# Optimization experiments

Hardware: AMD Instinct MI355X
Metric: run time of the kernel (lower is better)

The kernel has to match this reference:

```python
import math
import jax, jax.numpy as jnp
from jax import lax

D_MODEL = 1024
BATCH = 16
SEQ = 256
DEPTH = 2
DEC_BATCH = 4
DEC_SEQ = 2048
PAST_LEN = 512

GRID_W = 64
N_EVEN = (DEPTH + 1) // 2
N_ODD = DEPTH // 2
MLSTM_HEADS = 4
MLSTM_WIDTH = D_MODEL // 2
MLSTM_HD = MLSTM_WIDTH // MLSTM_HEADS
MLSTM_CHUNK = 64
HYENA_WIDTH = D_MODEL // 2
N_BANDS = 16
FILTER_EMB = 2 * N_BANDS + 1
FILTER_HIDDEN = 64
DECAY_FAST = 0.3
DECAY_SLOW = 1.5
DECAY_TARGET = 1e-2
NA_HEADS = 16
NA_HD = D_MODEL // NA_HEADS
NA_KH = 8
NA_KW = 16
Q_BLOCK = 128
FF = 2816
CONV_W = 3
EPS = 1e-6
IN_AB = 4 * MLSTM_WIDTH + 4 * MLSTM_HEADS + 3 * HYENA_WIDTH


F32 = jnp.float32


def rmsnorm(x, g):
    x32 = x.astype(F32)
    y = x32 * lax.rsqrt(jnp.mean(x32 * x32, axis=-1, keepdims=True) + EPS)
    return (y * g.astype(F32)).astype(x.dtype)


def dwconv3(x, w):
    xp = jnp.pad(x, ((0, 0), (1, 1), (0, 0)))
    return xp[:, :-2] * w[0] + xp[:, 1:-1] * w[1] + xp[:, 2:] * w[2]


def adaln(cvec, w, b):
    mod = jax.nn.silu(cvec) @ w + b
    return jnp.split(mod[:, None, :], 6, axis=-1)


def mlstm_chunked(q, k, v, ig, lf, C0, n0, m0):
    B, H, L, d = q.shape
    nc = L // MLSTM_CHUNK

    def to_chunks(t):
        return jnp.moveaxis(t.reshape((B, H, nc, MLSTM_CHUNK) + t.shape[3:]), 2, 0)

    lower = jnp.tril(jnp.ones((MLSTM_CHUNK, MLSTM_CHUNK), dtype=bool))

    def step(carry, xs):
        C, n, m = carry
        qc, kc, vc, ic, fc = xs
        b = jnp.cumsum(fc, axis=-1)
        dmat = jnp.where(lower, b[..., :, None] - b[..., None, :] + ic[..., None, :], -jnp.inf)
        m_inter = b + m[..., None]
        m_t = jnp.maximum(m_inter, jnp.max(dmat, axis=-1))
        s = jnp.exp(dmat - m_t[..., None]) * jnp.einsum('bhtd,bhsd->bhts', qc, kc)
        sc = jnp.exp(m_inter - m_t)
        num = sc[..., None] * jnp.einsum('bhtd,bhde->bhte', qc, C) + jnp.einsum('bhts,bhse->bhte', s, vc)
        den = sc * jnp.einsum('bhtd,bhd->bht', qc, n) + jnp.sum(s, axis=-1)
        hc = num / jnp.maximum(jnp.abs(den), jnp.exp(-m_t))[..., None]
        b_end = b[..., -1]
        to_end = b_end[..., None] - b + ic
        m_new = jnp.maximum(b_end + m, jnp.max(to_end, axis=-1))
        w = jnp.exp(to_end - m_new[..., None])
        decay = jnp.exp(b_end + m - m_new)
        C_new = decay[..., None, None] * C + jnp.einsum('bhs,bhsd,bhse->bhde', w, kc, vc)
        n_new = decay[..., None] * n + jnp.einsum('bhs,bhsd->bhd', w, kc)
        return (C_new, n_new, m_new), hc

    xs = (to_chunks(q), to_chunks(k), to_chunks(v), to_chunks(ig), to_chunks(lf))
    (C, n, m), hs = lax.scan(step, (C0, n0, m0), xs)
    return jnp.moveaxis(hs, 0, 2).reshape(B, H, L, d), (C, n, m)


def mlstm_bidir(q, k, v, gates, state0):
    B, L, _ = q.shape

    def heads(t):
        return t.astype(F32).reshape(B, L, MLSTM_HEADS, MLSTM_HD).transpose(0, 2, 1, 3)

    qh, kh, vh = heads(q), heads(k) * (MLSTM_HD ** -0.5), heads(v)
    g = gates.astype(F32).transpose(0, 2, 1)
    i_f, f_f, i_b, f_b = jnp.split(g, 4, axis=1)
    C0, n0, m0 = state0[0].astype(F32), state0[1].astype(F32), state0[2].astype(F32)
    h_f, (Cf, nf, mf) = mlstm_chunked(qh, kh, vh, i_f, jax.nn.log_sigmoid(f_f), C0[:, 0], n0[:, 0], m0[:, 0])

    def flip(t):
        return jnp.flip(t, axis=2)

    h_b, (Cb, nb, mb) = mlstm_chunked(flip(qh), flip(kh), flip(vh), flip(i_b), flip(jax.nn.log_sigmoid(f_b)),
                                      C0[:, 1], n0[:, 1], m0[:, 1])
    h = h_f + flip(h_b)
    state = (jnp.stack([Cf, Cb], axis=1), jnp.stack([nf, nb], axis=1), jnp.stack([mf, mb], axis=1))
    return h, state


def hyena_filters(L, w1, b1, w2, b2, w3, freq):
    t = jnp.linspace(0.0, 1.0, L, dtype=F32)[:, None]
    wpos = 2.0 * math.pi * jnp.arange(L, dtype=F32)[:, None] / L
    bands = jnp.linspace(1e-4, N_BANDS - 1, N_BANDS, dtype=F32)[None, :]
    z = jnp.concatenate([t, jnp.cos(bands * wpos), -jnp.sin(bands * wpos)], axis=-1)
    fr = freq.astype(F32)
    hdn = jnp.sin(fr * (z @ w1.astype(F32) + b1.astype(F32)))
    hdn = jnp.sin(fr * (hdn @ w2.astype(F32) + b2.astype(F32)))
    filt = hdn @ w3.astype(F32)
    max_decay = math.log(DECAY_TARGET) / DECAY_FAST
    min_decay = math.log(DECAY_TARGET) / DECAY_SLOW
    deltas = jnp.abs(jnp.linspace(min_decay, max_decay, HYENA_WIDTH, dtype=F32))
    decay = jnp.exp(-t * jnp.concatenate([deltas, deltas])[None, :])
    filt = filt * decay
    return filt[:, :HYENA_WIDTH], filt[:, HYENA_WIDTH:]


def long_conv_bidir(u, h_past, h_future):
    B, L, C = u.shape
    two_sided = jnp.concatenate([h_past, jnp.zeros((1, C), F32), h_future[1:][::-1]], axis=0)
    U = jnp.fft.rfft(u, n=2 * L, axis=1)
    K = jnp.fft.rfft(two_sided, axis=0)
    return jnp.fft.irfft(U * K[None], n=2 * L, axis=1)[:, :L]


def mixer_ab(h, state0, w_in, b_gates, w_conv_qk, g_head, w_conv_hy, w_f1, b_f1, w_f2, b_f2, w_f3, freq,
             hy_bias, w_out):
    B, L, _ = h.shape
    MW = MLSTM_WIDTH
    proj = h @ w_in
    qk_raw = proj[..., :2 * MW]
    v_m = proj[..., 2 * MW:3 * MW]
    o_pre = proj[..., 3 * MW:4 * MW]
    gates = proj[..., 4 * MW:4 * MW + 4 * MLSTM_HEADS] + b_gates
    hy = proj[..., 4 * MW + 4 * MLSTM_HEADS:]
    qk = jax.nn.silu(dwconv3(qk_raw, w_conv_qk))
    hm, state = mlstm_bidir(qk[..., :MW], qk[..., MW:], v_m, gates, state0)
    hm = hm * lax.rsqrt(jnp.mean(hm * hm, axis=-1, keepdims=True) + EPS)
    hm = hm.transpose(0, 2, 1, 3).reshape(B, L, MW) * g_head.astype(F32)
    y_m = (hm * jax.nn.sigmoid(o_pre.astype(F32))).astype(h.dtype)
    hy = dwconv3(hy, w_conv_hy)
    v_h, x1, x2 = jnp.split(hy, 3, axis=-1)
    u = (x1 * v_h).astype(F32)
    h_past, h_future = hyena_filters(L, w_f1, b_f1, w_f2, b_f2, w_f3, freq)
    y_h = x2.astype(F32) * (long_conv_bidir(u, h_past, h_future) + hy_bias.astype(F32) * u)
    out = jnp.concatenate([y_m, y_h.astype(h.dtype)], axis=-1) @ w_out
    return out, (state[0].astype(h.dtype), state[1].astype(h.dtype), state[2].astype(h.dtype))


def na_heads(t):
    B, L, _ = t.shape
    return t.reshape(B, L, NA_HEADS, NA_HD).transpose(0, 2, 1, 3)


def dense_attention(q, k, v):
    B, H, L, d = q.shape
    nb = L // Q_BLOCK
    qb = jnp.moveaxis(q.reshape(B, H, nb, Q_BLOCK, d), 2, 0)

    def block(qi):
        s = jnp.einsum('bhqd,bhkd->bhqk', qi, k).astype(F32) * (d ** -0.5)
        p = jax.nn.softmax(s, axis=-1)
        return jnp.einsum('bhqk,bhkd->bhqd', p.astype(v.dtype), v)

    o = lax.map(block, qb)
    return jnp.moveaxis(o, 0, 2).reshape(B, H, L, d)


def mixer_c_context(h, w_in, w_out):
    B, L, _ = h.shape
    q, k, v = jnp.split(h @ w_in, 3, axis=-1)
    q, k, v = na_heads(q), na_heads(k), na_heads(v)
    o = dense_attention(q, k, v)
    return o.transpose(0, 2, 1, 3).reshape(B, L, D_MODEL) @ w_out, k, v


def na_attention(q, k, v, k_ctx, v_ctx, rpb):
    B, H, L, d = q.shape
    R = L // GRID_W
    kh = min(NA_KH, R)
    rows = jnp.arange(R)
    cols = jnp.arange(GRID_W)
    r_start = jnp.clip(rows - kh // 2, 0, R - kh)
    key_rows = r_start[:, None] + jnp.arange(kh)[None, :]
    c_start = jnp.clip(cols - NA_KW // 2, 0, GRID_W - NA_KW)
    col_mask = (cols[None, :] >= c_start[:, None]) & (cols[None, :] < c_start[:, None] + NA_KW)
    qg = q.reshape(B, H, R, GRID_W, d) * (d ** -0.5)
    kg = k.reshape(B, H, R, GRID_W, d)[:, :, key_rows]
    vg = v.reshape(B, H, R, GRID_W, d)[:, :, key_rows]
    s_loc = jnp.einsum('bhrqd,bhrjwd->bhrqjw', qg, kg).astype(F32)
    idx_r = key_rows - rows[:, None] + (NA_KH - 1)
    idx_c = jnp.clip(cols[None, :] - cols[:, None] + (NA_KW - 1), 0, 2 * NA_KW - 2)
    bias = rpb[:, idx_r[:, None, :, None], idx_c[None, :, None, :]]
    s_loc = jnp.where(col_mask[:, None, :], s_loc + bias.astype(F32)[None], -jnp.inf)
    s_ctx = jnp.einsum('bhrqd,bhnd->bhrqn', qg, k_ctx).astype(F32)
    n_loc = kh * GRID_W
    s = jnp.concatenate([s_loc.reshape(B, H, R, GRID_W, n_loc), s_ctx], axis=-1)
    p = jax.nn.softmax(s, axis=-1).astype(v.dtype)
    p_loc = p[..., :n_loc].reshape(B, H, R, GRID_W, kh, GRID_W)
    p_ctx = p[..., n_loc:]
    o = jnp.einsum('bhrqjw,bhrjwd->bhrqd', p_loc, vg) + jnp.einsum('bhrqn,bhnd->bhrqd', p_ctx, v_ctx)
    return o.reshape(B, H, L, d)


def mixer_c_latent(h, k_ctx, v_ctx, w_in, rpb, w_out):
    B, L, _ = h.shape
    q, k, v = jnp.split(h @ w_in, 3, axis=-1)
    o = na_attention(na_heads(q), na_heads(k), na_heads(v), k_ctx, v_ctx, rpb)
    return o.transpose(0, 2, 1, 3).reshape(B, L, D_MODEL) @ w_out


def conv_ffn(h, w_up, w_conv, w_down):
    a, g = jnp.split(h @ w_up, 2, axis=-1)
    return (jax.nn.gelu(dwconv3(a, w_conv)) * g) @ w_down


def setup_inputs(seed: int = 0) -> dict:
    key = jax.random.key(seed)
    ks = jax.random.split(key, 40)

    def nrm(i, shape, scale):
        return jax.random.normal(ks[i], shape, F32) * scale

    D = D_MODEL
    H = MLSTM_HEADS
    gate_noise = nrm(10, (N_EVEN, 4, H), 0.1)
    f_bias = jnp.linspace(3.0, 6.0, H, dtype=F32)[None, :]
    b_gates = jnp.concatenate([gate_noise[:, 0], gate_noise[:, 1] + f_bias,
                               gate_noise[:, 2], gate_noise[:, 3] + f_bias], axis=-1)
    return {
        'x_prompt': nrm(0, (BATCH, SEQ, D), 1.0),
# ... rest of the reference not shown
```

## Files before the change

kernel.hip:

```cpp
#include <hip/hip_runtime.h>
#include <cstdio>
#include <cstdint>
namespace pg8 {
#define PG8_LAS __attribute__((address_space(3)))
typedef unsigned short bf16_t;
typedef short bf16x8 __attribute__((ext_vector_type(8)));
typedef float f32x4 __attribute__((ext_vector_type(4)));
typedef unsigned u32x4 __attribute__((ext_vector_type(4)));
constexpr int BM = 256, BK = 64, HALF = 128, HTB = HALF * BK * 2  , STAGE_BYTES = 8 * HTB, NXCD = 8, WGM = 8;

__host__ __device__ __forceinline__ int lds_byte(int r, int c) { const int st = (r >> 4) * 2 + (c >> 5), rr = r & 15, cc = c & 31, ob = rr * 64 + cc * 2; return st * 1024 + (ob ^ (((ob >> 9) & 1) << 5)); }
__host__ __device__ __forceinline__ void stage_rc(int b, int& R, int& C) { const int st = b / 1024, sb = b % 1024, swz = sb ^ (((sb >> 9) & 1) << 5); R = (st >> 1) * 16 + swz / 64; C = (st & 1) * 32 + (swz % 64) / 2; }
__host__ __device__ __forceinline__ int perm32(int rho) { const int n = rho >> 4, i = rho & 15; return 8 * (i >> 2) + 4 * n + (i & 3); }

struct Unit { int pm, pn; };
struct Gemm { const bf16_t* A; const bf16_t* Bt; int M, N, K; };

struct StaticOrder {
    int nM, nN, nwg, G, c;
    __host__ __device__ void init(int M, int N, int G_, int c_) { nM = M / BM; nN = N / BM; nwg = nM * nN; G = G_; c = c_; }
    __host__ __device__ bool next(int i, Unit& u) const {
        const long L = (long)i * G + c; if (L >= nwg) return false;
        int wgid = (int)L; { const int q = nwg / NXCD, r = nwg % NXCD, xcd = wgid % NXCD, off = wgid / NXCD; wgid = (xcd < r ? xcd * (q + 1) : r * (q + 1) + (xcd - r) * q) + off; }
        const int nig = WGM * nN, gid = wgid / nig, fm = gid * WGM, gsz = (nM - fm) < WGM ? (nM - fm) : WGM;
        u.pm = fm + ((wgid % nig) % gsz); u.pn = (wgid % nig) / gsz; return true;
    }
    __device__ __forceinline__ void a_ready(const Unit&) const {}
    __device__ __forceinline__ void done(const Unit&) const {}
};

__device__ __forceinline__ unsigned cvt_pk_bf16(float lo, float hi) { unsigned r; asm volatile("v_cvt_pk_bf16_f32 %0, %1, %2" : "=v"(r) : "v"(lo), "v"(hi)); return r; }
typedef float f32x2 __attribute__((ext_vector_type(2)));
__device__ __forceinline__ f32x2 gelu_pk(f32x2 v) {
    const f32x2 av = __builtin_elementwise_abs(v), d = av * 0.2316418882f + 1.0f;
    f32x2 t; t.x = __builtin_amdgcn_rcpf(d.x); t.y = __builtin_amdgcn_rcpf(d.y);
    f32x2 q = t * 0.5307027145f + (-0.7265760135f); q = q * t + 0.7107068705f; q = q * t + (-0.142248368f); q = q * t + 0.127414796f; q = q * t;
// ... 59 lines not shown
        for (int bj = 0; bj < 2; ++bj)
#pragma unroll
            for (int n = 0; n < 2; ++n) gv[bj][n] = *(const f32x4*)(g + col0 + bj * HALF + 4 * n);
#pragma unroll
        for (int ai = 0; ai < 2; ++ai)
#pragma unroll
            for (int m = 0; m < 4; ++m) { bf16_t* rowp = Dl + (size_t)(row0 + ai * HALF + m * 16) * 1024 + col0;
#pragma unroll
                for (int bj = 0; bj < 2; ++bj) { const f32x4 v0 = acc[ai][bj][m][0] * gv[bj][0], v1 = acc[ai][bj][m][1] * gv[bj][1];
                    u32x4 w; w.x = pkbf(v0[0], v0[1]); w.y = pkbf(v0[2], v0[3]); w.z = pkbf(v1[0], v1[1]); w.w = pkbf(v1[2], v1[3]);
                    *(u32x4*)(rowp + bj * HALF) = w; } }
    }
};
struct EpiQKV {
    static constexpr bool PERM = true, AFTER_DRAIN = false;
    bf16_t* Q; size_t qkv_stride; float* outk; size_t kv_stride;
    __device__ __forceinline__ void operator()(const f32x4 (&acc)[2][2][4][2], const Unit& u, int wr, int wc, int fr, int fq) const {
        const int t = u.pn >> 2; const int colt = (u.pn & 3) * BM;
        bf16_t* base = Q + (size_t)t * qkv_stride; float* fo = outk + (size_t)(t == 2 ? 1 : 0) * kv_stride; const float sc = t == 0 ? 0.18033688011112042f : 1.0f;
        const int row0 = u.pm * BM + wr * 64 + fr, col0 = colt + wc * 32 + 8 * fq;
        const bool cache = (t != 0) && (u.pm < 16);
#pragma unroll
        for (int ai = 0; ai < 2; ++ai)
#pragma unroll
            for (int m = 0; m < 4; ++m) { const int row = row0 + ai * HALF + m * 16; bf16_t* rowp = base + (size_t)row * 1024 + col0;
#pragma unroll
                for (int bj = 0; bj < 2; ++bj) { const f32x4 v0 = acc[ai][bj][m][0] * sc, v1 = acc[ai][bj][m][1] * sc;
                    u32x4 w; w.x = pkbf(v0[0], v0[1]); w.y = pkbf(v0[2], v0[3]); w.z = pkbf(v1[0], v1[1]); w.w = pkbf(v1[2], v1[3]);
                    *(u32x4*)(rowp + bj * HALF) = w;
                    if (cache) { const int col = col0 + bj * HALF, hh = col >> 6, d = col & 63, b = row >> 8, tt = row & 255;
                        float* p = fo + ((size_t)((b * 16 + hh) * 256 + tt)) * 64 + d; *(f32x4*)p = v0; *(f32x4*)(p + 4) = v1; } } }
    }
};
template <int CTRL> __device__ __forceinline__ float dpp_mov(float old, float src) {
    return __builtin_bit_cast(float, __builtin_amdgcn_update_dpp(__builtin_bit_cast(int, old), __builtin_bit_cast(int, src), CTRL, 0xF, 0xF, false)); }
struct EpiFfn {
    static constexpr bool PERM = true, AFTER_DRAIN = false;
    bf16_t* act; const float* wconv; float* abnd; float* gbnd; PG8_LAS float* xch;
    __device__ __forceinline__ void operator()(const f32x4 (&acc)[2][2][4][2], const Unit& u, int wr, int wc, int fr, int fq) const {
        constexpr int FFW = 2816;
        const int cl = 32 * wc + 8 * fq, col8 = 128 * u.pn + cl;
        float w0[8], w1[8], w2[8];
        { const f32x4 a0 = *(const f32x4*)(wconv + col8), a1 = *(const f32x4*)(wconv + col8 + 4), b0 = *(const f32x4*)(wconv + FFW + col8), b1 = *(const f32x4*)(wconv + FFW + col8 + 4),
                      c0 = *(const f32x4*)(wconv + 2 * FFW + col8), c1 = *(const f32x4*)(wconv + 2 * FFW + col8 + 4);
#pragma unroll
          for (int i = 0; i < 4; ++i) { w0[i] = a0[i]; w0[4 + i] = a1[i]; w1[i] = b0[i]; w1[4 + i] = b1[i]; w2[i] = c0[i]; w2[4 + i] = c1[i]; } }
// ... 158 lines not shown
typedef float f32x4 __attribute__((ext_vector_type(4)));
typedef float f32x16 __attribute__((ext_vector_type(16)));
typedef short bf16x8 __attribute__((ext_vector_type(8)));
typedef unsigned u32x2 __attribute__((ext_vector_type(2)));
typedef unsigned u32x4 __attribute__((ext_vector_type(4)));
#define MFMA32(a, b, c) __builtin_amdgcn_mfma_f32_32x32x16_bf16((a), (b), (c), 0, 0, 0)

#ifndef MK_ONE_LAUNCH
#define MK_ONE_LAUNCH 1
#endif
namespace mk {
constexpr int NWAVES = 8, NTHR = 512;
constexpr int D = 1024, M = 12288, MPR = 4096;
constexpr int NPROJ = 3840, FF = 2816;
constexpr float EPS = 1e-6f;
constexpr int NPHASES = 20;
constexpr size_t OFF_C = 12582912, OFF_N = 14680064, OFF_MM = 14696448, OFF_K = 14696576, OFF_V = 18890880;
constexpr size_t MiB = 1u << 20;
constexpr size_t WS_CTL = 0, CTL_ZERO_BYTES = 1 * MiB;
constexpr size_t WS_MODP = 105 * MiB;
constexpr size_t WS_MODF = 5 * MiB;
constexpr size_t WS_GATES = 6 * MiB;
constexpr size_t WS_AS = 7 * MiB, WS_MS = 7 * MiB + 512 * 1024, WS_BS = 8 * MiB;
constexpr size_t WS_H2 = 10 * MiB;
constexpr size_t WS_NS = 9 * MiB;
constexpr size_t WS_R2048 = 12 * MiB;
constexpr size_t WS_R256 = 16 * MiB;
constexpr size_t WS_CK = 22 * MiB, WS_CV = 26 * MiB;
constexpr size_t WS_WAB = 30 * MiB, WS_WOAB = 38 * MiB, WS_WC = 40 * MiB, WS_WOC = 46 * MiB, WS_WUP = 48 * MiB, WS_WDN = 70 * MiB;
constexpr size_t WS_H = 81 * MiB;
constexpr size_t WS_BIG = 105 * MiB;
// ... 358 lines not shown
#pragma unroll
        for (int k = 0; k < 32; ++k) if (k < per) {
            float x = logsig_f(lf[k] + bf_);
#pragma unroll
            for (int o = 1; o < 64; o <<= 1) { const float n = __shfl_up(x, o); if (lane >= o) x += n; }
            const float b = cb_ + x, av = (iv[k] + bi) - b;
            float y = av;
#pragma unroll
            for (int o = 1; o < 64; o <<= 1) { const float n = __shfl_up(y, o); if (lane >= o) y = fmaxf(y, n); }
            const float Mv = fmaxf(cM, y);
            const int p = 64 * k + lane, t = dir ? L - 1 - p : p; const size_t o_ = (size_t)(base + t) * 8 + dir * 4 + h;
            aS[o_] = av; MSv[o_] = Mv; bS[o_] = b;
            cb_ = __shfl(b, 63); cM = __shfl(Mv, 63); }
    }
}
DI void ph_ffn_fix(const Args& a, int layer, int tid, int bid, int G) {
    const float* abnd = (const float*)(a.ws + WS_ABND); const float* gbnd = (const float*)(a.ws + WS_GBND); bf16* act = (bf16*)(a.ws + WS_FG); const float* w = a.in[I_WCFFN] + (size_t)layer * 3 * FF;
    for (int i = bid * NTHR + tid; i < 96 * FF; i += G * NTHR) { const int c = i % FF, rr = i / FF, pm = rr >> 1, which = rr & 1, row = pm * 256 + (which ? 255 : 0);
        int sbase, L; row_seq(row, sbase, L);
        float prev, cur, next;
        if (which == 0) { cur = abnd[(size_t)(pm * 4 + 0) * FF + c]; next = abnd[(size_t)(pm * 4 + 1) * FF + c]; prev = row > sbase ? abnd[(size_t)((pm - 1) * 4 + 3) * FF + c] : 0.f; }
        else { cur = abnd[(size_t)(pm * 4 + 3) * FF + c]; prev = abnd[(size_t)(pm * 4 + 2) * FF + c]; next = row < sbase + L - 1 ? abnd[(size_t)((pm + 1) * 4 + 0) * FF + c] : 0.f; }
        const float v = w[c] * prev + w[FF + c] * cur + w[2 * FF + c] * next;
        act[(size_t)row * FF + c] = (bf16)(pk2(gelu_tanh_f(v) * gbnd[(size_t)(pm * 2 + which) * FF + c], 0.f) & 0xffffu); }
}
template <int DK> DI void stage_k_rows(LAS bf16* Kst, const bf16* src, size_t ld, int tid) {
    constexpr int CPR = DK / 8;
#pragma unroll
    for (int c = tid; c < 64 * CPR; c += NTHR) { const int key = c / CPR, ch = c % CPR;
        const u32x4 v = *(const u32x4*)(src + (size_t)key * ld + ch * 8); *(LAS u32x4*)(Kst + key * (DK + 8) + ch * 8) = v; }
}
template <int DV> DI void stage_v_transposed(LAS bf16* Vst, const bf16* src, size_t ld, int tid) {
    constexpr int NCH = DV / 8;
#pragma unroll
    for (int c = tid; c < 64 * NCH; c += NTHR) { const int key = c & 63, ch = c >> 6;
        const u32x4 v = *(const u32x4*)(src + (size_t)key * ld + ch * 8); LAS bf16* d = Vst + (ch * 8) * 72 + key;
        d[0] = (bf16)(v.x & 0xffffu); d[72] = (bf16)(v.x >> 16); d[144] = (bf16)(v.y & 0xffffu); d[216] = (bf16)(v.y >> 16);
        d[288] = (bf16)(v.z & 0xffffu); d[360] = (bf16)(v.z >> 16); d[432] = (bf16)(v.w & 0xffffu); d[504] = (bf16)(v.w >> 16); }
}
// ... 79 lines not shown
            __syncthreads();
            const float sc = __expf(Mref - Mt);
            float dq = 0.f;
#pragma unroll
            for (int i = 0; i < 8; ++i) { float q[8]; const u32x4 qq = __builtin_bit_cast(u32x4, QF(i));
                unpack8(qq, q);
#pragma unroll
                for (int j = 0; j < 8; ++j) { dq += q[j] * n0s[16 * i + 8 * hh + j]; q[j] *= sc; }
                const bf16x8 Qs = __builtin_bit_cast(bf16x8, pack8(q));
#pragma unroll
                for (int eb = 0; eb < 4; ++eb) { const bf16x8 cf = *(const LAS bf16x8*)(C0t + (32 * eb + lt) * 136 + 16 * i + 8 * hh); O[eb] = MFMA32(cf, Qs, O[eb]); }
                asm volatile("" ::: "memory"); }
            den += sc * dq;
        }
        const int kt_lo = 4 * qt, kt_hi = 4 * qt + 3;
        u32x4 kreg[2], vreg[2];
#define ML_LOAD(kt_) do { const int kr0_ = base + 64 * (kt_); _Pragma("unroll") for (int i_ = 0; i_ < 2; ++i_) { const int c_ = tid + NTHR * i_; \
            kreg[i_] = *(const u32x4*)(KB + (size_t)(kr0_ + (c_ >> 4)) * 512 + h * 128 + (c_ & 15) * 8); \
            vreg[i_] = *(const u32x4*)(proj + (size_t)(kr0_ + (c_ & 63)) * NPROJ + 1024 + h * 128 + (c_ >> 6) * 8); } \
            } while (0)
        ML_LOAD(kt_lo);
#pragma unroll 1
        for (int kt = kt_lo; kt <= kt_hi; ++kt) {
            __syncthreads();
#pragma unroll
            for (int i_ = 0; i_ < 2; ++i_) { const int c_ = tid + NTHR * i_;
                *(LAS u32x4*)(Kst + (c_ >> 4) * 136 + (c_ & 15) * 8) = kreg[i_];
                LAS bf16* d = Vst + ((c_ >> 6) * 8) * 72 + (c_ & 63); const u32x4 v = vreg[i_];
                d[0] = (bf16)(v.x & 0xffffu); d[72] = (bf16)(v.x >> 16); d[144] = (bf16)(v.y & 0xffffu); d[216] = (bf16)(v.y >> 16);
                d[288] = (bf16)(v.z & 0xffffu); d[360] = (bf16)(v.z >> 16); d[432] = (bf16)(v.w & 0xffffu); d[504] = (bf16)(v.w >> 16); }
            if (tid < 64) aT[tid] = aS[(size_t)(base + 64 * kt + tid) * 8 + dir * 4 + h];
            if (kt < kt_hi) ML_LOAD(kt + 1);
            __syncthreads();
#pragma unroll 1
            for (int sub = 0; sub < 2; ++sub) {
                const int s0 = 64 * kt + 32 * sub;
                const bool skip = dir ? (s0 + 31 < q0) : (s0 > q0 + 31);
                if (!skip) {
                    f32x16 S;
#pragma unroll
                    for (int r = 0; r < 16; ++r) S[r] = 0.f;
#pragma unroll
                    for (int i = 0; i < 8; ++i) { const bf16x8 kf = *(const LAS bf16x8*)(Kst + (32 * sub + lt) * 136 + 16 * i + 8 * hh); S = MFMA32(kf, QF(i), S); }
                    const bool diag = (s0 == q0);
                    const int vlo = (diag && dir) ? lt : 0, vhi = (diag && !dir) ? lt : 31;
#pragma unroll
// ... 27 lines not shown
#pragma unroll
                for (int g = 0; g < 4; ++g) { const f32x4 v = *(const f32x4*)(hp + 32 * eb + 8 * g);
#pragma unroll
                    for (int j = 0; j < 4; ++j) { const float x = __builtin_fmaf(O[eb][4 * g + j], inv, v[j]); O[eb][4 * g + j] = x; ss = __builtin_fmaf(x, x, ss); }
                    asm volatile("" ::: "memory"); }
            ss += __shfl_xor(ss, 32);
            const float rs = rsqrtf(ss * (1.f / 128.f) + EPS);
            const float* gh = a.in[I_GMLSTM] + h * 128 + 4 * hh; const bf16* op = proj + (size_t)trow2 * NPROJ + 1536 + h * 128 + 4 * hh; bf16* yp = ycat + (size_t)trow2 * 1024 + h * 128 + 4 * hh;
#pragma unroll
            for (int eb = 0; eb < 4; ++eb)
#pragma unroll
                for (int g = 0; g < 4; ++g) { const int e = 32 * eb + 8 * g; const u32x2 ov = *(const u32x2*)(op + e); const f32x4 gv = *(const f32x4*)(gh + e);
                    const float o0 = __uint_as_float(ov.x << 16), o1 = __uint_as_float(ov.x & 0xffff0000u), o2 = __uint_as_float(ov.y << 16), o3 = __uint_as_float(ov.y & 0xffff0000u);
                    u32x2 w; w.x = pk2(O[eb][4 * g] * rs * gv[0] * sigm_f(o0), O[eb][4 * g + 1] * rs * gv[1] * sigm_f(o1));
                    w.y = pk2(O[eb][4 * g + 2] * rs * gv[2] * sigm_f(o2), O[eb][4 * g + 3] * rs * gv[3] * sigm_f(o3)); *(u32x2*)(yp + e) = w;
                    if (g & 1) asm volatile("" ::: "memory"); }
        }
    }
    __syncthreads();
#undef QF
}
DI void mlstm_state_unit(const Args& a, LAS unsigned char* lds, int seq, int h, int dir, int blk, int tid, int lane, int wave) {
    unsigned char* ws = a.ws;
    const bf16* KB = (const bf16*)(ws + WS_KB); const bf16* proj = (const bf16*)(ws + WS_PROJ);
    const float* aS = (const float*)(ws + WS_AS); const float* MSv = (const float*)(ws + WS_MS); const float* bS = (const float*)(ws + WS_BS);
    asm volatile("" : "+v"(lane), "+v"(tid));
    const bool isS = seq >= 16; const int base = (isS ? MPR + (seq - 16) * 2048 : seq * 256) + 256 * blk, lastrow = base + (dir ? 0 : 255);
    const float ML = MSv[(size_t)lastrow * 8 + dir * 4 + h], bL = bS[(size_t)lastrow * 8 + dir * 4 + h];
    LAS bf16* Kt = (LAS bf16*)lds;
    LAS bf16* Vst = (LAS bf16*)(lds + 18432);
    const int lt = lane & 31, hh = lane >> 5, db = wave >> 1, eb0 = 2 * (wave & 1);
// ... 107 lines not shown
    if (wave < 4) { const int bq = 4 * wave + (lt & 3), Ib = lt >> 2;
      const unsigned abase = sg * HY_CP + 2 * (256 + 8 + 8 * hh - i8), bbase = HY_UB + 2 * (bq * 776 + 256 + 32 * Ib + 8 * hh);
      const f32x16 acc = hy_mfma_loop(lds, abase, bbase, -7, 7);
#pragma unroll
      for (int r = 0; r < 16; ++r) { int t = 32 * Ib + (r & 3) + 8 * (r >> 2) + 4 * hh; asm volatile("" : "+v"(t));
          const float u = bf2f(Ub[bq * 776 + 256 + t]), x2 = bf2f(Xb[bq * 776 + 256 + t]);
          const float y = x2 * (acc[r] + hb * u); ycat[(size_t)(bq * 256 + t) * 1024] = (bf16)(pk2(y, 0.f) & 0xffffu); } }
    __syncthreads();
}
#ifndef MK_MB_S
#define MK_MB_S 1
#define MK_MB_P 1
#define MK_MA_H 1
#define MK_MA_S 1
#endif
constexpr int HY_A = 256;
DI void hyena_range(const Args& a, LAS unsigned char* lds, int c_lo, int c_hi, int widx, int nw, int tid, int lane, int wave) {
    if (c_hi - c_lo == 256 && nw % 64 == 0 && nw <= 256) { const int x = widx & 7, cnt = 256 / nw, c0 = c_lo + 64 * (x >> 1) + 32 * (x & 1) + (widx >> 3) * cnt;
        for (int c = 0; c < cnt; ++c) hyena_channel(a, lds, c0 + c, tid, lane, wave); }
    else for (int c = c_lo + widx; c < c_hi; c += nw) hyena_channel(a, lds, c, tid, lane, wave);
}
DI void ph_mixers_a(const Args& a, LAS unsigned char* lds, int tid, int lane, int wave, int bid, int G) {
    const int hyA = (G > 192) ? HY_A : 512;
    for (int rp = 0; rp < MK_MA_H; ++rp) hyena_range(a, lds, 0, hyA, bid, G, tid, lane, wave);
    for (int it = bid; it < 384; it += G) { const bool smp = it < 256; const int rr = smp ? it : it - 256;
        for (int rp = 0; rp < MK_MA_S; ++rp)
        mlstm_state_unit(a, lds, smp ? 16 + (rr >> 6) : (rr >> 3), smp ? (rr >> 4) & 3 : (rr >> 1) & 3, smp ? (rr >> 3) & 1 : rr & 1, smp ? rr & 7 : 0, tid, lane, wave); }
}
DI void ph_mixers_b(const Args& a, LAS unsigned char* lds, int tid, int lane, int wave, int bid, int G) {
    if (G > 192 && bid >= 192) hyena_range(a, lds, HY_A, 512, bid - 192, G - 192, tid, lane, wave);
    for (int it = bid; it < 192; it += G) { const bool smp = it < 128; const int rr = smp ? it : it - 128;
        for (int rp = 0; rp < (smp ? MK_MB_S : MK_MB_P); ++rp)
        mlstm_unit(a, lds, smp ? 16 + (rr >> 5) : (rr >> 2), smp ? (rr >> 3) & 3 : rr & 3, smp ? rr & 7 : 0, tid, lane, wave); }
}
DI void attn_unit(const Args& a, LAS unsigned char* lds, int kind, int b, int h, int blk, int tid, int lane, int wave) {
    unsigned char* ws = a.ws;
    const bf16* Q1 = (const bf16*)(ws + WS_Q1); const bf16* K1 = (const bf16*)(ws + WS_K1); const bf16* V1 = (const bf16*)(ws + WS_V1);
    const bf16* CK = (const bf16*)(ws + WS_CK); const bf16* CV = (const bf16*)(ws + WS_CV);
    bf16* obuf = (bf16*)(ws + WS_H);
    LAS bf16* Kst = (LAS bf16*)lds;
    LAS bf16* Vst = (LAS bf16*)(lds + 9216);
    LAS float* rpbs = (LAS float*)(lds + 18432);
    asm volatile("" : "+v"(lane), "+v"(tid));
    const int lt = lane & 31, hh = lane >> 5;
    int qrow, r = 0, qc = 0, nctx, nloc, kr_lo = 0, rs = 0, cs = 0;
// ... 84 lines not shown
        for (int g = 0; g < 4; ++g) { u32x2 w; w.x = pk2(O[eb][4 * g] * inv, O[eb][4 * g + 1] * inv); w.y = pk2(O[eb][4 * g + 2] * inv, O[eb][4 * g + 3] * inv);
            *(u32x2*)(op + 32 * eb + 8 * g + 4 * hh) = w; }
    __syncthreads();
#undef ATT_SRC
}
#ifndef MK_AT_N
#define MK_AT_N 1
#define MK_AT_C 1
#endif
DI void ph_attention(const Args& a, LAS unsigned char* lds, int tid, int lane, int wave, int bid, int G) {
    for (int it = bid; it < 768; it += G) {
        if (it < 512) { for (int rp = 0; rp < MK_AT_N; ++rp) attn_unit(a, lds, 1, it >> 7, (it >> 3) & 15, it & 7, tid, lane, wave); }
        else { const int r = it - 512; for (int rp = 0; rp < MK_AT_C; ++rp) attn_unit(a, lds, 0, r >> 4, r & 15, 0, tid, lane, wave); }
    }
}
__global__ void __launch_bounds__(NTHR, 2) mk_fwd(Args a) {
    extern __shared__ __attribute__((aligned(16))) unsigned char lds_raw[];
    LAS unsigned char* lds = (LAS unsigned char*)lds_raw;
    const int tid = threadIdx.x, lane = tid & 63, wave = __builtin_amdgcn_readfirstlane(tid >> 6), bid = blockIdx.x, G = gridDim.x;
    const int gw = bid * NWAVES + wave, NGW = G * NWAVES;
    unsigned char* ws = a.ws;
    for (int u = tid; u < (LDS_BYTES - LDSCTL_OFF) / 4; u += NTHR) ((LAS unsigned*)(lds + LDSCTL_OFF))[u] = 0u;
    __syncthreads();
    XcdBarrier bar; bar.bar = (unsigned*)(ws + WS_CTL) + CW_BAR; bar.x = 0; bar.st = nullptr;
    const bool multi = (a.ph_hi - a.ph_lo) > 1;
    if (multi) bar = xcd_barrier_post((unsigned*)(ws + WS_CTL) + CW_BAR, (volatile LAS unsigned*)(lds + MISC_OFF) + 8);
    float* out = a.out;
    float* modF = (float*)(ws + WS_MODF);
    bf16* hbuf = (bf16*)(ws + WS_H);
    bf16* dlt = (bf16*)(ws + WS_DL);
// ... 1 lines not shown
    const int lo = a.ph_lo, hi = a.ph_hi;
#ifndef MK_ONLY
#define MK_ONLY -1
#endif
#define IN(k) ((MK_ONLY < 0 || MK_ONLY == (k)) && lo <= (k) && (k) < hi)
#define SEAM(k) do { if ((k) + 1 < hi) xcd_barrier(bar); } while (0)
#ifndef MK_REPMASK
#define MK_REPMASK 0u
#endif
#define MK_REP(k) (((MK_REPMASK >> (k)) & 1u) ? 2 : 1)
#define PH(k, ...) if (IN(k)) { if (MK_REP(k) == 2) { __VA_ARGS__ xcd_barrier(bar); } { __VA_ARGS__ } SEAM(k); }
#define GEMM_UP(l) do { pg8::Gemm g{hbuf, (const bf16*)(ws + WS_WUP) + (size_t)(l) * 5632 * 1024, M, 2 * FF, D}; pg8::StaticOrder S; S.init(M, 2 * FF, G, bid); \
            pg8::EpiFfn E{(bf16*)(ws + WS_FG), a.in[I_WCFFN] + (size_t)(l) * 3 * FF, (float*)(ws + WS_ABND), (float*)(ws + WS_GBND), (LAS float*)(lds + XCH_OFF)}; \
            pg8::gemm_phase<pg8::EpiFfn, pg8::StaticOrder, true, true>(lds, g, S, E); } while (0)
#define GEMM_DOWN(l) do { pg8::Gemm g{(const bf16*)(ws + WS_FG), (const bf16*)(ws + WS_WDN) + (size_t)(l) * 1024 * FF, M, D, FF}; pg8::StaticOrder S; S.init(M, D, G, bid); \
            pg8::EpiDelta E{dlt, modF + (size_t)(l) * 5 * 6144 + 5 * 1024}; \
            pg8::gemm_phase<pg8::EpiDelta, pg8::StaticOrder, true, true>(lds, g, S, E); } while (0)
    PH(0, ph_prologue(a, lds, tid, lane, wave, bid, G);)
    PH(1, ph_modf_norm0(a, lds, tid, lane, wave, bid, G);)
    PH(2, pg8::Gemm g{hbuf, (const bf16*)(ws + WS_WAB), M, NPROJ, D}; pg8::StaticOrder S; S.init(M, NPROJ, G, bid);
            pg8::EpiProj E{(bf16*)(ws + WS_PROJ), NPROJ, (float*)(ws + WS_GATES), 8};
            pg8::gemm_phase<pg8::EpiProj, pg8::StaticOrder, true, true>(lds, g, S, E);)
    PH(3, ph_e1(a, lds, tid, gw, NGW, lane, wave, bid, G);)
    PH(4, ph_mixers_a(a, lds, tid, lane, wave, bid, G);)
    PH(5, ph_mixers_b(a, lds, tid, lane, wave, bid, G);)
    PH(6, pg8::Gemm g{hbuf, (const bf16*)(ws + WS_WOAB), M, D, D}; pg8::StaticOrder S; S.init(M, D, G, bid);
            pg8::EpiDelta E{dlt, modF + 2 * 1024};
            pg8::gemm_phase<pg8::EpiDelta, pg8::StaticOrder, true, true>(lds, g, S, E);
            { const int busy = (M / 256) * (D / 256); if (G > busy) { if (bid >= busy) bg_convert(a, lds, 1, bid - busy, G - busy, tid); } else bg_convert(a, lds, 1, bid, G, tid); })
    PH(7, ph_norm(a.in[I_XP], xsB, dlt, out, a.in[I_GFFN], modF, 3, 4, hbuf, gw, NGW, lane);)
    PH(8, GEMM_UP(0);)
    PH(9, ph_ffn_fix(a, 0, tid, bid, G);)
    PH(10, GEMM_DOWN(0); { const int busy = (M / 256) * (D / 256); if (G > busy) { if (bid >= busy) bg_convert(a, lds, 2, bid - busy, G - busy, tid); } else bg_convert(a, lds, 2, bid, G, tid); })
    PH(11, ph_norm(out, out, dlt, out, a.in[I_GMIX] + D, modF + 5 * 6144, 0, 1, hbuf, gw, NGW, lane);)
    PH(12, pg8::Gemm g{hbuf, (const bf16*)(ws + WS_WC), M, 3 * D, D}; pg8::StaticOrder S; S.init(M, 3 * D, G, bid);
            pg8::EpiQKV E{(bf16*)(ws + WS_Q1), (size_t)(WS_K1 - WS_Q1) / 2, out + OFF_K, (size_t)(OFF_V - OFF_K)};
            pg8::gemm_phase<pg8::EpiQKV, pg8::StaticOrder, true, true>(lds, g, S, E);
            { const int nt_ = (M / 256) * (3 * D / 256), full = nt_ % G; if (full > 0 && full < G) { if (bid >= full) bg_convert(a, lds, 3, bid - full, G - full, tid); } else bg_convert(a, lds, 3, bid, G, tid); })
    PH(13, ph_attention(a, lds, tid, lane, wave, bid, G);)
    PH(14, pg8::Gemm g{hbuf, (const bf16*)(ws + WS_WOC), M, D, D}; pg8::StaticOrder S; S.init(M, D, G, bid);
            pg8::EpiDelta E{dlt, modF + 5 * 6144 + 2 * 1024};
            pg8::gemm_phase<pg8::EpiDelta, pg8::StaticOrder, true, true>(lds, g, S, E);)
    PH(15, ph_norm(out, out, dlt, out, a.in[I_GFFN] + D, modF + 5 * 6144, 3, 4, hbuf, gw, NGW, lane);)
    PH(16, GEMM_UP(1);)
    PH(17, ph_ffn_fix(a, 1, tid, bid, G);)
    PH(18, GEMM_DOWN(1);)
    PH(19, ph_final_norm(out, dlt, a.in[I_GFIN], gw, NGW, lane);)
#undef IN
#undef SEAM
}
}

extern "C" void kernel_launch(void* const* d_in, const int* in_sizes, int n_in, void* d_out, int out_size, void* d_ws, size_t ws_size, hipStream_t stream) {
    using namespace mk;
    static int grid = 0;
    if (grid == 0) {
        if (n_in != 33 || out_size != 23085184 || ws_size < WS_END) { fprintf(stderr, "kernel_launch: unexpected shapes: n_in %d out %d ws %zu\n", n_in, out_size, ws_size); grid = -1; return; }
        int dev = 0, cus = 0, per_cu = 0;
        if (hipGetDevice(&dev) != hipSuccess || hipDeviceGetAttribute(&cus, hipDeviceAttributeMultiprocessorCount, dev) != hipSuccess) { grid = -1; return; }
        if (hipFuncSetAttribute((const void*)mk_fwd, hipFuncAttributeMaxDynamicSharedMemorySize, LDS_BYTES) != hipSuccess) { fprintf(stderr, "kernel_launch: hipFuncSetAttribute failed\n"); grid = -1; return; }
        if (hipOccupancyMaxActiveBlocksPerMultiprocessor(&per_cu, (const void*)mk_fwd, NTHR, LDS_BYTES) != hipSuccess || per_cu < 1) { fprintf(stderr, "kernel_launch: occupancy query says %d\n", per_cu); per_cu = 1; }
        (void)hipGetLastError();
// ... 17 lines not shown
```

Measured before the change: 1.207 ms.

## Fold FFN boundary fix into down GEMM, move cache writes off QKV epilogue

Removes the two standalone FFN boundary-fix phases. Each workgroup now repairs the boundary rows of its own M-panel right before the down-projection GEMM, which cuts two grid-wide barriers. The fp32 K/V cache writes leave the QKV GEMM epilogue and become a background pass run by idle blocks during the output-projection GEMM. It also prefetches the mLSTM gate scalar into a register, rebalances the Hyena channel split across the two mixer phases for a 256-block grid, and force-inlines the tile scheduler. The trade-off is redundant boundary-fix work when one panel is handled by several N-tiles, and extra K/V re-reads from workspace.

Result: no change. 1.194 ms (-1.1%).

```diff
diff --git a/kernel.hip b/kernel.hip
--- a/kernel.hip
+++ b/kernel.hip
@@ -19,7 +19,7 @@
 struct StaticOrder {
     int nM, nN, nwg, G, c;
     __host__ __device__ void init(int M, int N, int G_, int c_) { nM = M / BM; nN = N / BM; nwg = nM * nN; G = G_; c = c_; }
-    __host__ __device__ bool next(int i, Unit& u) const {
+    __host__ __device__ __forceinline__ bool next(int i, Unit& u) const {
         const long L = (long)i * G + c; if (L >= nwg) return false;
         int wgid = (int)L; { const int q = nwg / NXCD, r = nwg % NXCD, xcd = wgid % NXCD, off = wgid / NXCD; wgid = (xcd < r ? xcd * (q + 1) : r * (q + 1) + (xcd - r) * q) + off; }
         const int nig = WGM * nN, gid = wgid / nig, fm = gid * WGM, gsz = (nM - fm) < WGM ? (nM - fm) : WGM;
@@ -109,12 +109,11 @@
 };
 struct EpiQKV {
     static constexpr bool PERM = true, AFTER_DRAIN = false;
-    bf16_t* Q; size_t qkv_stride; float* outk; size_t kv_stride;
+    bf16_t* Q; size_t qkv_stride;
     __device__ __forceinline__ void operator()(const f32x4 (&acc)[2][2][4][2], const Unit& u, int wr, int wc, int fr, int fq) const {
         const int t = u.pn >> 2; const int colt = (u.pn & 3) * BM;
-        bf16_t* base = Q + (size_t)t * qkv_stride; float* fo = outk + (size_t)(t == 2 ? 1 : 0) * kv_stride; const float sc = t == 0 ? 0.18033688011112042f : 1.0f;
+        bf16_t* base = Q + (size_t)t * qkv_stride; const float sc = t == 0 ? 0.18033688011112042f : 1.0f;
         const int row0 = u.pm * BM + wr * 64 + fr, col0 = colt + wc * 32 + 8 * fq;
-        const bool cache = (t != 0) && (u.pm < 16);
 #pragma unroll
         for (int ai = 0; ai < 2; ++ai)
 #pragma unroll
@@ -122,9 +121,7 @@
 #pragma unroll
                 for (int bj = 0; bj < 2; ++bj) { const f32x4 v0 = acc[ai][bj][m][0] * sc, v1 = acc[ai][bj][m][1] * sc;
                     u32x4 w; w.x = pkbf(v0[0], v0[1]); w.y = pkbf(v0[2], v0[3]); w.z = pkbf(v1[0], v1[1]); w.w = pkbf(v1[2], v1[3]);
-                    *(u32x4*)(rowp + bj * HALF) = w;
-                    if (cache) { const int col = col0 + bj * HALF, hh = col >> 6, d = col & 63, b = row >> 8, tt = row & 255;
-                        float* p = fo + ((size_t)((b * 16 + hh) * 256 + tt)) * 64 + d; *(f32x4*)p = v0; *(f32x4*)(p + 4) = v1; } } }
+                    *(u32x4*)(rowp + bj * HALF) = w; } }
     }
 };
 template <int CTRL> __device__ __forceinline__ float dpp_mov(float old, float src) {
@@ -313,7 +310,7 @@
 constexpr int D = 1024, M = 12288, MPR = 4096;
 constexpr int NPROJ = 3840, FF = 2816;
 constexpr float EPS = 1e-6f;
-constexpr int NPHASES = 20;
+constexpr int NPHASES = 18;
 constexpr size_t OFF_C = 12582912, OFF_N = 14680064, OFF_MM = 14696448, OFF_K = 14696576, OFF_V = 18890880;
 constexpr size_t MiB = 1u << 20;
 constexpr size_t WS_CTL = 0, CTL_ZERO_BYTES = 1 * MiB;
@@ -702,15 +699,17 @@
             cb_ = __shfl(b, 63); cM = __shfl(Mv, 63); }
     }
 }
-DI void ph_ffn_fix(const Args& a, int layer, int tid, int bid, int G) {
+DI void ffn_fix_panel(const Args& a, int layer, int pm, int tid) {
     const float* abnd = (const float*)(a.ws + WS_ABND); const float* gbnd = (const float*)(a.ws + WS_GBND); bf16* act = (bf16*)(a.ws + WS_FG); const float* w = a.in[I_WCFFN] + (size_t)layer * 3 * FF;
-    for (int i = bid * NTHR + tid; i < 96 * FF; i += G * NTHR) { const int c = i % FF, rr = i / FF, pm = rr >> 1, which = rr & 1, row = pm * 256 + (which ? 255 : 0);
+    for (int i = tid; i < 2 * FF; i += NTHR) { const int c = i % FF, which = i / FF, row = pm * 256 + (which ? 255 : 0);
         int sbase, L; row_seq(row, sbase, L);
         float prev, cur, next;
         if (which == 0) { cur = abnd[(size_t)(pm * 4 + 0) * FF + c]; next = abnd[(size_t)(pm * 4 + 1) * FF + c]; prev = row > sbase ? abnd[(size_t)((pm - 1) * 4 + 3) * FF + c] : 0.f; }
         else { cur = abnd[(size_t)(pm * 4 + 3) * FF + c]; prev = abnd[(size_t)(pm * 4 + 2) * FF + c]; next = row < sbase + L - 1 ? abnd[(size_t)((pm + 1) * 4 + 0) * FF + c] : 0.f; }
         const float v = w[c] * prev + w[FF + c] * cur + w[2 * FF + c] * next;
         act[(size_t)row * FF + c] = (bf16)(pk2(gelu_tanh_f(v) * gbnd[(size_t)(pm * 2 + which) * FF + c], 0.f) & 0xffffu); }
+    asm volatile("s_waitcnt vmcnt(0)" ::: "memory");
+    __syncthreads();
 }
 template <int DK> DI void stage_k_rows(LAS bf16* Kst, const bf16* src, size_t ld, int tid) {
     constexpr int CPR = DK / 8;
@@ -820,11 +819,11 @@
             den += sc * dq;
         }
         const int kt_lo = 4 * qt, kt_hi = 4 * qt + 3;
-        u32x4 kreg[2], vreg[2];
+        u32x4 kreg[2], vreg[2]; float areg = 0.f;
 #define ML_LOAD(kt_) do { const int kr0_ = base + 64 * (kt_); _Pragma("unroll") for (int i_ = 0; i_ < 2; ++i_) { const int c_ = tid + NTHR * i_; \
             kreg[i_] = *(const u32x4*)(KB + (size_t)(kr0_ + (c_ >> 4)) * 512 + h * 128 + (c_ & 15) * 8); \
             vreg[i_] = *(const u32x4*)(proj + (size_t)(kr0_ + (c_ & 63)) * NPROJ + 1024 + h * 128 + (c_ >> 6) * 8); } \
-            } while (0)
+            if (tid < 64) areg = aS[(size_t)(kr0_ + tid) * 8 + dir * 4 + h]; } while (0)
         ML_LOAD(kt_lo);
 #pragma unroll 1
         for (int kt = kt_lo; kt <= kt_hi; ++kt) {
@@ -835,7 +834,7 @@
                 LAS bf16* d = Vst + ((c_ >> 6) * 8) * 72 + (c_ & 63); const u32x4 v = vreg[i_];
                 d[0] = (bf16)(v.x & 0xffffu); d[72] = (bf16)(v.x >> 16); d[144] = (bf16)(v.y & 0xffffu); d[216] = (bf16)(v.y >> 16);
                 d[288] = (bf16)(v.z & 0xffffu); d[360] = (bf16)(v.z >> 16); d[432] = (bf16)(v.w & 0xffffu); d[504] = (bf16)(v.w >> 16); }
-            if (tid < 64) aT[tid] = aS[(size_t)(base + 64 * kt + tid) * 8 + dir * 4 + h];
+            if (tid < 64) aT[tid] = areg;
             if (kt < kt_hi) ML_LOAD(kt + 1);
             __syncthreads();
 #pragma unroll 1
@@ -893,7 +892,7 @@
                     const float o0 = __uint_as_float(ov.x << 16), o1 = __uint_as_float(ov.x & 0xffff0000u), o2 = __uint_as_float(ov.y << 16), o3 = __uint_as_float(ov.y & 0xffff0000u);
                     u32x2 w; w.x = pk2(O[eb][4 * g] * rs * gv[0] * sigm_f(o0), O[eb][4 * g + 1] * rs * gv[1] * sigm_f(o1));
                     w.y = pk2(O[eb][4 * g + 2] * rs * gv[2] * sigm_f(o2), O[eb][4 * g + 3] * rs * gv[3] * sigm_f(o3)); *(u32x2*)(yp + e) = w;
-                    if (g & 1) asm volatile("" ::: "memory"); }
+                    if (g == 3) asm volatile("" ::: "memory"); }
         }
     }
     __syncthreads();
@@ -1031,21 +1030,22 @@
 #define MK_MA_H 1
 #define MK_MA_S 1
 #endif
-constexpr int HY_A = 256;
+constexpr int HY_A1 = 256, HY_A2 = 384;
 DI void hyena_range(const Args& a, LAS unsigned char* lds, int c_lo, int c_hi, int widx, int nw, int tid, int lane, int wave) {
-    if (c_hi - c_lo == 256 && nw % 64 == 0 && nw <= 256) { const int x = widx & 7, cnt = 256 / nw, c0 = c_lo + 64 * (x >> 1) + 32 * (x & 1) + (widx >> 3) * cnt;
+    const int nch = c_hi - c_lo, nlines = nch / 64;
+    if (nch % 64 == 0 && nw % 8 == 0 && nch % nw == 0 && 64 % (8 * nlines) == 0) { const int x = widx & 7, cnt = nch / nw, c0 = c_lo + x * 8 * nlines + (widx >> 3) * cnt;
         for (int c = 0; c < cnt; ++c) hyena_channel(a, lds, c0 + c, tid, lane, wave); }
     else for (int c = c_lo + widx; c < c_hi; c += nw) hyena_channel(a, lds, c, tid, lane, wave);
 }
 DI void ph_mixers_a(const Args& a, LAS unsigned char* lds, int tid, int lane, int wave, int bid, int G) {
-    const int hyA = (G > 192) ? HY_A : 512;
-    for (int rp = 0; rp < MK_MA_H; ++rp) hyena_range(a, lds, 0, hyA, bid, G, tid, lane, wave);
+    if (G == 256) { for (int rp = 0; rp < MK_MA_H; ++rp) { hyena_range(a, lds, 0, HY_A1, bid, G, tid, lane, wave); if (bid >= 128) hyena_range(a, lds, HY_A1, HY_A2, bid - 128, 128, tid, lane, wave); } }
+    else hyena_range(a, lds, 0, 512, bid, G, tid, lane, wave);
     for (int it = bid; it < 384; it += G) { const bool smp = it < 256; const int rr = smp ? it : it - 256;
         for (int rp = 0; rp < MK_MA_S; ++rp)
         mlstm_state_unit(a, lds, smp ? 16 + (rr >> 6) : (rr >> 3), smp ? (rr >> 4) & 3 : (rr >> 1) & 3, smp ? (rr >> 3) & 1 : rr & 1, smp ? rr & 7 : 0, tid, lane, wave); }
 }
 DI void ph_mixers_b(const Args& a, LAS unsigned char* lds, int tid, int lane, int wave, int bid, int G) {
-    if (G > 192 && bid >= 192) hyena_range(a, lds, HY_A, 512, bid - 192, G - 192, tid, lane, wave);
+    if (G == 256 && bid >= 192) hyena_range(a, lds, HY_A2, 512, bid - 192, 64, tid, lane, wave);
     for (int it = bid; it < 192; it += G) { const bool smp = it < 128; const int rr = smp ? it : it - 128;
         for (int rp = 0; rp < (smp ? MK_MB_S : MK_MB_P); ++rp)
         mlstm_unit(a, lds, smp ? 16 + (rr >> 5) : (rr >> 2), smp ? (rr >> 3) & 3 : rr & 3, smp ? rr & 7 : 0, tid, lane, wave); }
@@ -1160,6 +1160,14 @@
         else { const int r = it - 512; for (int rp = 0; rp < MK_AT_C; ++rp) attn_unit(a, lds, 0, r >> 4, r & 15, 0, tid, lane, wave); }
     }
 }
+DI void cache_out(const Args& a, int widx, int nw, int tid) {
+    const bf16* K1 = (const bf16*)(a.ws + WS_K1); const bf16* V1 = (const bf16*)(a.ws + WS_V1);
+    for (int i = widx * NTHR + tid; i < 2 * MPR * 128; i += nw * NTHR) { const int ten = i >= MPR * 128, j = ten ? i - MPR * 128 : i, row = j >> 7, c8 = (j & 127) * 8;
+        float f[8]; unpack8(*(const u32x4*)((ten ? V1 : K1) + (size_t)row * 1024 + c8), f);
+        const int hh = c8 >> 6, d = c8 & 63, b = row >> 8, tt = row & 255;
+        float* p = a.out + (ten ? OFF_V : OFF_K) + ((size_t)((b * 16 + hh) * 256 + tt)) * 64 + d;
+        *(f32x4*)p = (f32x4){f[0], f[1], f[2], f[3]}; *(f32x4*)(p + 4) = (f32x4){f[4], f[5], f[6], f[7]}; }
+}
 __global__ void __launch_bounds__(NTHR, 2) mk_fwd(Args a) {
     extern __shared__ __attribute__((aligned(16))) unsigned char lds_raw[];
     LAS unsigned char* lds = (LAS unsigned char*)lds_raw;
@@ -1191,6 +1199,7 @@
             pg8::EpiFfn E{(bf16*)(ws + WS_FG), a.in[I_WCFFN] + (size_t)(l) * 3 * FF, (float*)(ws + WS_ABND), (float*)(ws + WS_GBND), (LAS float*)(lds + XCH_OFF)}; \
             pg8::gemm_phase<pg8::EpiFfn, pg8::StaticOrder, true, true>(lds, g, S, E); } while (0)
 #define GEMM_DOWN(l) do { pg8::Gemm g{(const bf16*)(ws + WS_FG), (const bf16*)(ws + WS_WDN) + (size_t)(l) * 1024 * FF, M, D, FF}; pg8::StaticOrder S; S.init(M, D, G, bid); \
+            { pg8::Unit u_; for (int i_ = 0; S.next(i_, u_); ++i_) ffn_fix_panel(a, (l), u_.pm, tid); }     \
             pg8::EpiDelta E{dlt, modF + (size_t)(l) * 5 * 6144 + 5 * 1024}; \
             pg8::gemm_phase<pg8::EpiDelta, pg8::StaticOrder, true, true>(lds, g, S, E); } while (0)
     PH(0, ph_prologue(a, lds, tid, lane, wave, bid, G);)
@@ -1207,22 +1216,21 @@
             { const int busy = (M / 256) * (D / 256); if (G > busy) { if (bid >= busy) bg_convert(a, lds, 1, bid - busy, G - busy, tid); } else bg_convert(a, lds, 1, bid, G, tid); })
     PH(7, ph_norm(a.in[I_XP], xsB, dlt, out, a.in[I_GFFN], modF, 3, 4, hbuf, gw, NGW, lane);)
     PH(8, GEMM_UP(0);)
-    PH(9, ph_ffn_fix(a, 0, tid, bid, G);)
-    PH(10, GEMM_DOWN(0); { const int busy = (M / 256) * (D / 256); if (G > busy) { if (bid >= busy) bg_convert(a, lds, 2, bid - busy, G - busy, tid); } else bg_convert(a, lds, 2, bid, G, tid); })
-    PH(11, ph_norm(out, out, dlt, out, a.in[I_GMIX] + D, modF + 5 * 6144, 0, 1, hbuf, gw, NGW, lane);)
-    PH(12, pg8::Gemm g{hbuf, (const bf16*)(ws + WS_WC), M, 3 * D, D}; pg8::StaticOrder S; S.init(M, 3 * D, G, bid);
-            pg8::EpiQKV E{(bf16*)(ws + WS_Q1), (size_t)(WS_K1 - WS_Q1) / 2, out + OFF_K, (size_t)(OFF_V - OFF_K)};
+    PH(9, GEMM_DOWN(0); { const int busy = (M / 256) * (D / 256); if (G > busy) { if (bid >= busy) bg_convert(a, lds, 2, bid - busy, G - busy, tid); } else bg_convert(a, lds, 2, bid, G, tid); })
+    PH(10, ph_norm(out, out, dlt, out, a.in[I_GMIX] + D, modF + 5 * 6144, 0, 1, hbuf, gw, NGW, lane);)
+    PH(11, pg8::Gemm g{hbuf, (const bf16*)(ws + WS_WC), M, 3 * D, D}; pg8::StaticOrder S; S.init(M, 3 * D, G, bid);
+            pg8::EpiQKV E{(bf16*)(ws + WS_Q1), (size_t)(WS_K1 - WS_Q1) / 2};
             pg8::gemm_phase<pg8::EpiQKV, pg8::StaticOrder, true, true>(lds, g, S, E);
             { const int nt_ = (M / 256) * (3 * D / 256), full = nt_ % G; if (full > 0 && full < G) { if (bid >= full) bg_convert(a, lds, 3, bid - full, G - full, tid); } else bg_convert(a, lds, 3, bid, G, tid); })
-    PH(13, ph_attention(a, lds, tid, lane, wave, bid, G);)
-    PH(14, pg8::Gemm g{hbuf, (const bf16*)(ws + WS_WOC), M, D, D}; pg8::StaticOrder S; S.init(M, D, G, bid);
+    PH(12, ph_attention(a, lds, tid, lane, wave, bid, G);)
+    PH(13, pg8::Gemm g{hbuf, (const bf16*)(ws + WS_WOC), M, D, D}; pg8::StaticOrder S; S.init(M, D, G, bid);
             pg8::EpiDelta E{dlt, modF + 5 * 6144 + 2 * 1024};
-            pg8::gemm_phase<pg8::EpiDelta, pg8::StaticOrder, true, true>(lds, g, S, E);)
-    PH(15, ph_norm(out, out, dlt, out, a.in[I_GFFN] + D, modF + 5 * 6144, 3, 4, hbuf, gw, NGW, lane);)
-    PH(16, GEMM_UP(1);)
-    PH(17, ph_ffn_fix(a, 1, tid, bid, G);)
-    PH(18, GEMM_DOWN(1);)
-    PH(19, ph_final_norm(out, dlt, a.in[I_GFIN], gw, NGW, lane);)
+            pg8::gemm_phase<pg8::EpiDelta, pg8::StaticOrder, true, true>(lds, g, S, E);
+            { const int busy = (M / 256) * (D / 256); if (G > busy) { if (bid >= busy) cache_out(a, bid - busy, G - busy, tid); } else cache_out(a, bid, G, tid); })
+    PH(14, ph_norm(out, out, dlt, out, a.in[I_GFFN] + D, modF + 5 * 6144, 3, 4, hbuf, gw, NGW, lane);)
+    PH(15, GEMM_UP(1);)
+    PH(16, GEMM_DOWN(1);)
+    PH(17, ph_final_norm(out, dlt, a.in[I_GFIN], gw, NGW, lane);)
 #undef IN
 #undef SEAM
 }
```
